# Kernel tuning notes

Measured on AMD Instinct MI355X. Metric: run time of the kernel, lower is better.

## Reference

```python
import math
import jax
import jax.numpy as jnp
from jax import lax
import numpy as np

D_MODEL = 1024
BATCH = 2
SEQ = 8192
DEPTH = 2

N_META = 16
BLOCK = 128
META_PAD = BLOCK - N_META
ROPE_THETA = 10000.0
LN_EPS = 1e-5
NEG = -1e30

DA_HEADS = 4
DA_DIM = 64
WB_HEADS = 8
WB_KV = 2
WB_DIM = 64
WINDOW = 128
MC_HEADS = 4
MC_QK = 128
MC_V = 128
CONV_W = 3
N_BRANCH = 3
BRANCH_W = 512
N_GROUPS = 4
EXP_PER_GROUP = 8
N_EXPERTS = N_GROUPS * EXP_PER_GROUP
TOP_K = 2
D_EXPERT = 512

A_Q = DA_HEADS * 2 * DA_DIM
A_K = DA_HEADS * 2 * DA_DIM
A_V = DA_HEADS * 2 * DA_DIM
B_Q = WB_HEADS * WB_DIM
B_K = WB_KV * WB_DIM
B_V = WB_KV * WB_DIM
C_Q = MC_HEADS * MC_QK
C_K = MC_HEADS * MC_QK
C_V = MC_HEADS * MC_V
C_O = MC_HEADS * MC_V
C_G = 4 * MC_HEADS
GATE_W = N_BRANCH * D_MODEL
SPLITS = (A_Q, A_K, A_V, B_Q, B_K, B_V, C_Q, C_K, C_V, C_O, C_G, GATE_W)
D_IN = sum(SPLITS)


F32 = jnp.float32


def layer_norm(x, g, b):
    x32 = x.astype(F32)
    mu = x32.mean(-1, keepdims=True)
    var = jnp.square(x32 - mu).mean(-1, keepdims=True)
    return ((x32 - mu) * lax.rsqrt(var + LN_EPS) * g.astype(F32) + b.astype(F32)).astype(x.dtype)


def rope_tables(length, dim):
    pos = jnp.arange(length, dtype=F32)
    inv = 1.0 / (ROPE_THETA ** (jnp.arange(0, dim, 2, dtype=F32) / dim))
    ang = pos[:, None] * inv[None, :]
    return jnp.cos(ang), jnp.sin(ang)


def apply_rope(x, cos, sin):
    shape = (cos.shape[0],) + (1,) * (x.ndim - 3) + (cos.shape[1],)
    c = cos.reshape(shape).astype(x.dtype)
    s = sin.reshape(shape).astype(x.dtype)
    x1, x2 = jnp.split(x, 2, axis=-1)
    return jnp.concatenate([x1 * c - x2 * s, x2 * c + x1 * s], axis=-1)


def pad_front(x, n, value=0.0):
    return jnp.pad(x, [(0, 0), (n, 0)] + [(0, 0)] * (x.ndim - 2), constant_values=value)


def diff_attention(q, k, v, lam, lam_init, norm_g):
    bsz, length = q.shape[:2]
    qp = pad_front(q, META_PAD)
    nb = qp.shape[1] // BLOCK
    qb = qp.reshape(bsz, nb, BLOCK, DA_HEADS, 2, DA_DIM).transpose(1, 0, 2, 3, 4, 5)
    scale = DA_DIM ** -0.5

    def one_block(qblk):
        s = jnp.einsum('bqhcd,bkhcd->bhcqk', qblk, k).astype(F32) * scale
        p = jax.nn.softmax(s, axis=-1)
        a = p[:, :, 0] - lam * p[:, :, 1]
        return jnp.einsum('bhqk,bkhe->bqhe', a.astype(v.dtype), v)

    o = lax.map(one_block, qb)
    o = o.transpose(1, 0, 2, 3, 4).reshape(bsz, nb * BLOCK, DA_HEADS, 2 * DA_DIM)[:, META_PAD:]
    o32 = o.astype(F32)
    o32 = o32 * lax.rsqrt(jnp.mean(jnp.square(o32), -1, keepdims=True) + LN_EPS) * norm_g.astype(F32) * (1.0 - lam_init)
    return o32.astype(v.dtype).reshape(bsz, length, A_V)


def windowed_gqa(q, k, v, sink):
    bsz, length = q.shape[:2]
    lp = length + META_PAD
    nb = lp // BLOCK
    grp = WB_HEADS // WB_KV
    qb = pad_front(q, META_PAD).reshape(bsz, nb, BLOCK, WB_KV, grp, WB_DIM)
    k_meta, v_meta = k[:, :N_META], v[:, :N_META]

    def band(t):
        tp = jnp.pad(t, [(0, 0), (META_PAD + BLOCK, BLOCK), (0, 0), (0, 0)])
        tp = tp.reshape(bsz, nb + 2, BLOCK, WB_KV, WB_DIM)
        return jnp.concatenate([tp[:, :-2], tp[:, 1:-1], tp[:, 2:]], axis=2)

    kb, vb = band(k), band(v)
    scale = WB_DIM ** -0.5
    s_band = jnp.einsum('bnqkgd,bnskd->bnkgqs', qb, kb).astype(F32) * scale
    s_meta = jnp.einsum('bnqkgd,bmkd->bnkgqm', qb, k_meta).astype(F32) * scale
    qidx = jnp.arange(nb)[:, None] * BLOCK + jnp.arange(BLOCK)[None, :]
    kidx = (jnp.arange(nb)[:, None] - 1) * BLOCK + jnp.arange(3 * BLOCK)[None, :]
    valid = ((kidx[:, None, :] >= BLOCK) & (kidx[:, None, :] < lp)
             & (jnp.abs(qidx[:, :, None] - kidx[:, None, :]) <= WINDOW))
    s_band = jnp.where(valid[None, :, None, None], s_band, NEG)
    s_sink = jnp.broadcast_to(sink.astype(F32).reshape(1, 1, WB_KV, grp, 1, 1), s_meta.shape[:-1] + (1,))
    p = jax.nn.softmax(jnp.concatenate([s_band, s_meta, s_sink], axis=-1), axis=-1)
    p_band = p[..., :3 * BLOCK].astype(v.dtype)
    p_meta = p[..., 3 * BLOCK:3 * BLOCK + N_META].astype(v.dtype)
    o = (jnp.einsum('bnkgqs,bnskd->bnqkgd', p_band, vb)
         + jnp.einsum('bnkgqm,bmkd->bnqkgd', p_meta, v_meta))
    return o.reshape(bsz, lp, B_Q)[:, META_PAD:]


def mlstm_direction(q, k, v, li, lf):
    bsz, lp, heads, dk = q.shape
    dv = v.shape[-1]
    nch = lp // BLOCK

    def chunks(t):
        return jnp.moveaxis(t.reshape((bsz, nch, BLOCK, heads) + t.shape[3:]), 3, 1)

    qc, kc, vc, lic, lfc = chunks(q), chunks(k), chunks(v), chunks(li), chunks(lf)
    b = jnp.cumsum(lfc, axis=-1)
    g = b[..., -1]
    a = g[..., None] - b + lic
    tril = jnp.tril(jnp.ones((BLOCK, BLOCK), dtype=bool))
    dmat = jnp.where(tril, b[..., :, None] - b[..., None, :] + lic[..., None, :], NEG)

    def step(carry, inp):
        c_st, n_st, m_st = carry
        k_i, v_i, a_i, g_i = inp
        m_new = jnp.maximum(g_i + m_st, a_i.max(-1))
        decay = jnp.exp(g_i + m_st - m_new)
        w = jnp.exp(a_i - m_new[..., None])
        c_new = decay[..., None, None] * c_st + jnp.einsum('bhc,bhcd,bhce->bhde', w, k_i, v_i)
        n_new = decay[..., None] * n_st + jnp.einsum('bhc,bhcd->bhd', w, k_i)
        return (c_new, n_new, m_new), (c_st, n_st, m_st)

    init = (jnp.zeros((bsz, heads, dk, dv), F32), jnp.zeros((bsz, heads, dk), F32), jnp.zeros((bsz, heads), F32))
    xs = (jnp.moveaxis(kc, 2, 0), jnp.moveaxis(vc, 2, 0), jnp.moveaxis(a, 2, 0), jnp.moveaxis(g, 2, 0))
    _, (c_prev, n_prev, m_prev) = lax.scan(step, init, xs)
    c_prev = jnp.moveaxis(c_prev, 0, 2)
    n_prev = jnp.moveaxis(n_prev, 0, 2)
    m_prev = jnp.moveaxis(m_prev, 0, 2)
    inter_log = b + m_prev[..., None]
    m_t = jnp.maximum(inter_log, dmat.max(-1))
    inter = jnp.exp(inter_log - m_t)
    s = jnp.einsum('bhncd,bhnsd->bhncs', qc, kc) * jnp.exp(dmat - m_t[..., None])
    num = inter[..., None] * jnp.einsum('bhncd,bhnde->bhnce', qc, c_prev) + jnp.einsum('bhncs,bhnse->bhnce', s, vc)
    den = inter * jnp.einsum('bhncd,bhnd->bhnc', qc, n_prev) + s.sum(-1)
    h = num / jnp.maximum(jnp.abs(den), jnp.exp(-m_t))[..., None]
    return jnp.moveaxis(h, 1, 3).reshape(bsz, lp, heads, dv)


def mlstm_mixer(cq, ck, cv, co, cg, conv_w, conv_b, gate_b, norm_g):
    bsz, length, _ = cq.shape
    qk = jnp.concatenate([cq, ck], axis=-1)
    qk = lax.conv_general_dilated(qk, conv_w[:, None, :].astype(qk.dtype), (1,), [(CONV_W // 2, CONV_W // 2)],
                                  dimension_numbers=('NWC', 'WIO', 'NWC'), feature_group_count=C_Q + C_K)
    qk = jax.nn.silu(qk + conv_b.astype(qk.dtype)).astype(F32)
    q = qk[..., :C_Q].reshape(bsz, length, MC_HEADS, MC_QK)
    k = qk[..., C_Q:].reshape(bsz, length, MC_HEADS, MC_QK) * (MC_QK ** -0.5)
    v = cv.astype(F32).reshape(bsz, length, MC_HEADS, MC_V)
    gates = (cg.astype(F32) + gate_b.astype(F32)).reshape(bsz, length, 4, MC_HEADS)
    li_f = gates[:, :, 0]
    lf_f = jax.nn.log_sigmoid(gates[:, :, 1])
    li_b = gates[:, :, 2]
    lf_b = jax.nn.log_sigmoid(gates[:, :, 3])
    qp, kp, vp = pad_front(q, META_PAD), pad_front(k, META_PAD), pad_front(v, META_PAD)
    h_f = mlstm_direction(qp, kp, vp, pad_front(li_f, META_PAD, NEG), pad_front(lf_f, META_PAD))

    def flip(t):
        return jnp.flip(t, axis=1)

    h_b = flip(mlstm_direction(flip(qp), flip(kp), flip(vp),
                               flip(pad_front(li_b, META_PAD, NEG)), flip(pad_front(lf_b, META_PAD))))
    h = h_f[:, META_PAD:] + h_b[:, META_PAD:]
    mu = h.mean(-1, keepdims=True)
    var = jnp.square(h - mu).mean(-1, keepdims=True)
    hn = (h - mu) * lax.rsqrt(var + LN_EPS) * norm_g.astype(F32).reshape(MC_HEADS, MC_V)
    return (hn.reshape(bsz, length, C_V) * jax.nn.sigmoid(co.astype(F32))).astype(cq.dtype)


def token_mixer(h, cos, sin, lam_init, w_in, conv_w, conv_b, gate_b, lam_q1, lam_k1, lam_q2, lam_k2,
                diff_g, sink, mlstm_g, w_branch, w_out):
    bsz, length, _ = h.shape
    z = h @ w_in
    cuts = np.cumsum(SPLITS)[:-1].tolist()
    aq, ak, av, bq, bk, bv, cq, ck, cv, co, cg, gz = jnp.split(z, cuts, axis=-1)
    qa = apply_rope(aq.reshape(bsz, length, DA_HEADS, 2, DA_DIM), cos, sin)
    ka = apply_rope(ak.reshape(bsz, length, DA_HEADS, 2, DA_DIM), cos, sin)
    va = av.reshape(bsz, length, DA_HEADS, 2 * DA_DIM)
    lam = (jnp.exp(jnp.sum(lam_q1.astype(F32) * lam_k1.astype(F32)))
           - jnp.exp(jnp.sum(lam_q2.astype(F32) * lam_k2.astype(F32))) + lam_init)
    out_a = diff_attention(qa, ka, va, lam, lam_init, diff_g)
    qb = apply_rope(bq.reshape(bsz, length, WB_HEADS, WB_DIM), cos, sin)
    kb = apply_rope(bk.reshape(bsz, length, WB_KV, WB_DIM), cos, sin)
    vb = bv.reshape(bsz, length, WB_KV, WB_DIM)
    out_b = windowed_gqa(qb, kb, vb, sink)
    out_c = mlstm_mixer(cq, ck, cv, co, cg, conv_w, conv_b, gate_b, mlstm_g)
    gates = jax.nn.sigmoid(gz.reshape(bsz, length, N_BRANCH, D_MODEL))
    merged = (gates[:, :, 0] * (out_a @ w_branch[0])
              + gates[:, :, 1] * (out_b @ w_branch[1])
              + gates[:, :, 2] * (out_c @ w_branch[2]))
    return merged @ w_out


def hier_moe(h, w_rg, b_rg, w_re, b_re, w_gate, w_up, w_down):
    bsz, length, dm = h.shape
    n_tok = bsz * length
    xf = h.reshape(n_tok, dm)
    g_logits = (xf @ w_rg).astype(F32) + b_rg.astype(F32)
    g_prob = jax.nn.softmax(g_logits, axis=-1)
    g_sel = jnp.argmax(g_logits, axis=-1)
    p_grp = jnp.max(g_prob, axis=-1)
    e_logits = ((xf @ w_re).astype(F32) + b_re.astype(F32)).reshape(n_tok, N_GROUPS, EXP_PER_GROUP)
    e_logits = e_logits[jnp.arange(n_tok), g_sel]
    top_v, top_i = lax.top_k(e_logits, TOP_K)
    w_tok = jax.nn.softmax(top_v, axis=-1) * p_grp[:, None]
    expert = g_sel[:, None].astype(jnp.int32) * EXP_PER_GROUP + top_i.astype(jnp.int32)
    n_assign = n_tok * TOP_K
    n_blocks = -(-(n_assign + N_EXPERTS * (BLOCK - 1)) // BLOCK)
# ... rest of the reference not shown
```

## Files before the change

kernel.hip:

```cpp
#include <hip/hip_runtime.h>
#include <stdint.h>

#define DI __device__ __forceinline__
typedef unsigned short bf16_t;
typedef __attribute__((ext_vector_type(8))) short bf16x8;
typedef __attribute__((ext_vector_type(16))) float f32x16;
typedef __attribute__((ext_vector_type(2))) float f32x2;
typedef __attribute__((ext_vector_type(4))) float f32x4;
typedef __attribute__((ext_vector_type(4))) unsigned u32x4;
typedef __attribute__((ext_vector_type(2))) unsigned u32x2;
typedef __attribute__((ext_vector_type(2))) __bf16 bf16x2v;
#define MFMA32(a, b, c) __builtin_amdgcn_mfma_f32_32x32x16_bf16((a), (b), (c), 0, 0, 0)

constexpr int NB = 2, SEQ = 8192, NMETA = 16, L = 8208, T = NB * L, TP = 16512, D = 1024;
constexpr int DIN = 7440, DINP = 7680;
constexpr int LPAD = 8320, NCH = 65, MPAD = 112, LK = 8256;
constexpr int NEXP = 32, CAP = 2 * T, HROWS = 2 * T + NEXP * 256;
constexpr int NT = 256;
constexpr int CSTR = 64;
constexpr float LN_EPS = 1e-5f;
constexpr float NEGF = -1e30f;
constexpr int SMEM_TQ = 65536 + 4096 + 64;
constexpr float ALPHA = 1.41421356237309515f;
constexpr float QSCALE = 0.125f * 1.44269504088896341f;
// ... 862 lines not shown
  _Pragma("unroll") for (int i = 0; i < 8; ++i) {
    f32x2 x = mk2(s[2 * i], s[2 * i + 1]) - mk2(m, m);
    x.x = fexp2(x.x); x.y = fexp2(x.y);
    s[2 * i] = x.x; s[2 * i + 1] = x.y;
    rs2 += x;
  }
  ls += rs2.x + rs2.y;
  p0 = packfrag(s, 0); p1 = packfrag(s, 1);
}
constexpr int DA_PART = 2 * 4 * 16 * 64 + 256;
DI void dattn_item(const Params& P, int l, int it, bool part, char* smem) {
  const int tid = otid(), lane = tid & 63, w = tid >> 6, lr = lane & 31, lh = lane >> 5;
  const int bh = it & 7, jq = it >> 3;
  const int q0 = part ? 8192 : jq * 128 + 32 * w;
  const int qi = min(q0 + lr, L - 1);
  constexpr int NTILE = (L + 63) / 64;
  const int t0 = part ? 2 * jq : 0, t1 = part ? (jq == 63 ? NTILE : 2 * jq + 2) : NTILE;
  bf16x8 qf[2][4];
  _Pragma("unroll") for (int c = 0; c < 2; ++c) _Pragma("unroll") for (int ks = 0; ks < 4; ++ks)
    qf[c][ks] = ldfrag(P.qa + ((size_t)(bh * 2 + c) * L + qi) * 64 + 16 * ks + 8 * lh);
  f32x16 O[2][4];
  float m[2], ls[2];
  _Pragma("unroll") for (int c = 0; c < 2; ++c) {
    f32x16 s = zero16();
    const bf16_t* kp = P.ka + ((size_t)(bh * 2 + c) * L + t0 * 64 + kswap(lr)) * 64 + 8 * lh;
    _Pragma("unroll") for (int ks = 0; ks < 4; ++ks) s = MFMA32(ldfrag(kp + 16 * ks), qf[c][ks], s);
    float mx = s[0];
    _Pragma("unroll") for (int r = 1; r < 16; ++r) mx = fmaxf(mx, s[r]);
    m[c] = xmax32(mx); ls[c] = 0.f;
    _Pragma("unroll") for (int d = 0; d < 4; ++d) O[c][d] = zero16();
  }
  const unsigned vk = (unsigned)((w * 8 + (lane >> 3)) * 128 + (((lane & 7) ^ (4 * (w & 1) + (lane >> 4))) << 4));
  const unsigned vv = (unsigned)((w * 8 + (lane >> 3)) * (LK * 2) + (((lane & 7) ^ (4 * (w & 1) + (lane >> 4))) << 4));
  __syncthreads();
  dattn_issue(P, bh, t0 * 64, smem + (t0 & 1) * DA_STAGE, vk, vv, w);
  for (int t = t0; t < t1; ++t) {
    __syncthreads();
    if (t + 1 < t1) dattn_issue(P, bh, (t + 1) * 64, smem + ((t + 1) & 1) * DA_STAGE, vk, vv, w);
    const char* st = smem + (t & 1) * DA_STAGE;
    _Pragma("unroll") for (int kb = 0; kb < 2; ++kb) {
      if (part && ((((t - t0) * 2 + kb) & 3) != w)) continue;
      bf16x8 pf[2][2];
      _Pragma("unroll") for (int c = 0; c < 2; ++c) {
        f32x16 s;
        _Pragma("unroll") for (int r = 0; r < 16; ++r) s[r] = -m[c];
        const int krow = kb * 32 + kswap(lr);
        const char* kp = st + c * 8192 + krow * 128;
        _Pragma("unroll") for (int ks = 0; ks < 4; ++ks) s = MFMA32(*(const bf16x8*)(kp + (((2 * ks + lh) ^ swz(krow)) << 4)), qf[c][ks], s);
        if (t == NTILE - 1) {
          _Pragma("unroll") for (int r = 0; r < 16; ++r) if (t * 64 + kb * 32 + keyoff(r, lh) >= L) s[r] = -3.0e38f;
        }
        float mx = s[0];
        _Pragma("unroll") for (int r = 1; r < 16; ++r) mx = fmaxf(mx, s[r]);
        if (__any(mx > DA_THR)) {
          asm volatile("; rare: move the softmax reference" ::: "memory");
          const float dlt = fmaxf(xmax32(mx), 0.f);
          const float al = fexp2(-dlt);
          m[c] += dlt; ls[c] *= al;
          _Pragma("unroll") for (int d = 0; d < 4; ++d) _Pragma("unroll") for (int r = 0; r < 16; ++r) O[c][d][r] *= al;
          _Pragma("unroll") for (int r = 0; r < 16; ++r) s[r] -= dlt;
        }
        float rsum = 0.f;
        _Pragma("unroll") for (int r = 0; r < 16; ++r) { const float pv = fexp2(s[r]); s[r] = pv; rsum += pv; }
        ls[c] += rsum;
        pf[c][0] = packfrag(s, 0); pf[c][1] = packfrag(s, 1);
      }
      _Pragma("unroll") for (int d = 0; d < 4; ++d) {
        const int vrow = 32 * d + lr;
        const char* vp = st + 16384 + vrow * 128;
        const bf16x8 v0 = *(const bf16x8*)(vp + (((kb * 4 + lh) ^ swz(vrow)) << 4));
        const bf16x8 v1 = *(const bf16x8*)(vp + (((kb * 4 + 2 + lh) ^ swz(vrow)) << 4));
        _Pragma("unroll") for (int c = 0; c < 2; ++c) { O[c][d] = MFMA32(v0, pf[c][0], O[c][d]); O[c][d] = MFMA32(v1, pf[c][1], O[c][d]); }
      }
    }
  }
  _Pragma("unroll") for (int c = 0; c < 2; ++c) ls[c] = xsum32(ls[c]);
  if (part) {
    dattn_merge4(O, m, ls, smem, lane, w);
    if (w == 0) {
      float* pb = (float*)P.merged + (size_t)it * DA_PART + lane;
      _Pragma("unroll") for (int c = 0; c < 2; ++c) {
        _Pragma("unroll") for (int d = 0; d < 4; ++d) {
          float* pp = pb + (c * 4 + d) * 1024;
          asm volatile("" : "+v"(pp));
          _Pragma("unroll") for (int r = 0; r < 16; ++r) pp[r * 64] = O[c][d][r];
        }
        pb[8192 + c * 64] = m[c]; pb[8192 + 128 + c * 64] = ls[c];
      }
    }
    return;
  }
  dattn_finish(P, l, bh, q0, O, ls, lr, lh);
}
DI void da_qk(f32x16& s, const char* st, int c, int kb, int lr, int lh, const bf16x8 (&qf)[4]) {
  s = zero16();
  const int krow = kb * 32 + kswap(lr);
  const char* kp = st + c * 8192 + krow * 128;
  _Pragma("unroll") for (int ks = 0; ks < 4; ++ks) s = MFMA32(*(const bf16x8*)(kp + (((2 * ks + lh) ^ swz(krow)) << 4)), qf[ks], s);
}
DI void dattn_item8(const Params& P, int l, int it, char* smem_wg) {
  int tid = rtid(); asm volatile("" : "+v"(tid));
  const int lane = tid & 63, w = __builtin_amdgcn_readfirstlane(tid >> 6), g = w & 3, c = w >> 2, lr = lane & 31, lh = lane >> 5;
  const int bh = it & 7, jq = it >> 3;
  const int q0 = jq * 128 + 32 * g;
  constexpr int NT8 = (L + 127) / 128;
  bf16x8 qf[4];
  _Pragma("unroll") for (int ks = 0; ks < 4; ++ks) qf[ks] = ldfrag(P.qa + ((size_t)(bh * 2 + c) * L + q0 + lr) * 64 + 16 * ks + 8 * lh);
  f32x16 O[4];
  float m, ls = 0.f;
  {
    f32x16 s = zero16();
    const bf16_t* kp = P.ka + ((size_t)(bh * 2 + c) * L + kswap(lr)) * 64 + 8 * lh;
    _Pragma("unroll") for (int ks = 0; ks < 4; ++ks) s = MFMA32(ldfrag(kp + 16 * ks), qf[ks], s);
    float mx = s[0];
    _Pragma("unroll") for (int r = 1; r < 16; ++r) mx = fmaxf(mx, s[r]);
    m = xmax32(mx);
    _Pragma("unroll") for (int d = 0; d < 4; ++d) O[d] = zero16();
  }
  const unsigned vk = (unsigned)((g * 8 + (lane >> 3)) * 128 + (((lane & 7) ^ (4 * (g & 1) + (lane >> 4))) << 4));
  const unsigned vv = (unsigned)((g * 8 + (lane >> 3)) * (LK * 2) + (((lane & 7) ^ (4 * (g & 1) + (lane >> 4))) << 4));
  constexpr int ST8 = 2 * DA_STAGE;
  __syncthreads();
  dattn_issue(P, bh, c * 64, smem_wg + c * DA_STAGE, vk, vv, g);
  for (int t = 0; t < NT8; ++t) {
    __syncthreads();
    if (t + 1 < NT8) dattn_issue(P, bh, (t + 1) * 128 + c * 64, smem_wg + ((t + 1) & 1) * ST8 + c * DA_STAGE, vk, vv, g);
    const char* stt = smem_wg + (t & 1) * ST8;
    f32x16 S[4];
    _Pragma("unroll") for (int b = 0; b < 4; ++b) da_qk(S[b], stt + (b >> 1) * DA_STAGE, c, b & 1, lr, lh, qf);
    if (t == NT8 - 1) {
      asm volatile("; last key tile: mask" ::: "memory");
      _Pragma("unroll") for (int b = 0; b < 4; ++b) _Pragma("unroll") for (int r = 0; r < 16; ++r) if (t * 128 + b * 32 + keyoff(r, lh) >= L) S[b][r] = -3.0e38f;
    }
    float mx = S[0][0];
    _Pragma("unroll") for (int b = 0; b < 4; ++b) _Pragma("unroll") for (int r = 0; r < 16; ++r) mx = fmaxf(mx, S[b][r]);
    if (__any(mx - m > DA_THR)) {
      asm volatile("; rare: move the softmax reference" ::: "memory");
      const float dlt = fmaxf(xmax32(mx) - m, 0.f);
      const float al = fexp2(-dlt);
      m += dlt; ls *= al;
      _Pragma("unroll") for (int d = 0; d < 4; ++d) _Pragma("unroll") for (int r = 0; r < 16; ++r) O[d][r] *= al;
    }
    f32x2 rs2 = mk2(0.f, 0.f);
    const f32x2 mm = mk2(m, m);
    _Pragma("unroll") for (int h2 = 0; h2 < 2; ++h2) {
      bf16x8 pf[2][2];
      _Pragma("unroll") for (int kb = 0; kb < 2; ++kb) {
        f32x16& s = S[2 * h2 + kb];
        _Pragma("unroll") for (int i = 0; i < 8; ++i) {
          f32x2 x = mk2(s[2 * i], s[2 * i + 1]) - mm;
          x.x = fexp2(x.x); x.y = fexp2(x.y);
          s[2 * i] = x.x; s[2 * i + 1] = x.y;
          rs2 += x;
        }
        pf[kb][0] = packfrag(s, 0); pf[kb][1] = packfrag(s, 1);
      }
      const char* st = stt + h2 * DA_STAGE;
      _Pragma("unroll") for (int kb = 0; kb < 2; ++kb) _Pragma("unroll") for (int d = 0; d < 4; ++d) {
        const int vrow = 32 * d + lr;
        const char* vp = st + 16384 + vrow * 128;
        const bf16x8 v0 = *(const bf16x8*)(vp + (((kb * 4 + lh) ^ swz(vrow)) << 4));
        const bf16x8 v1 = *(const bf16x8*)(vp + (((kb * 4 + 2 + lh) ^ swz(vrow)) << 4));
        O[d] = MFMA32(v0, pf[kb][0], O[d]); O[d] = MFMA32(v1, pf[kb][1], O[d]);
      }
    }
    ls += rs2.x + rs2.y;
  }
  ls = xsum32(ls);
  float* xf = (float*)smem_wg + g * 4096;
  __syncthreads();
  if (c == 1) {
    const float i1 = P.lam[l] / ls;
    _Pragma("unroll") for (int d = 0; d < 4; ++d) _Pragma("unroll") for (int r = 0; r < 16; ++r) xf[(d * 16 + r) * 64 + lane] = O[d][r] * i1;
  }
  __syncthreads();
  if (c == 0) {
    const int b = bh >> 2, hh = bh & 3;
    const float omli = P.lam[2 + l], i0 = 1.f / ls;
    float ss = 0.f;
    _Pragma("unroll") for (int d = 0; d < 4; ++d) _Pragma("unroll") for (int r = 0; r < 16; ++r) { const float o = O[d][r] * i0 - xf[(d * 16 + r) * 64 + lane]; O[d][r] = o; ss += o * o; }
    ss = xsum32(ss);
    const float rs = rsqrtf(ss * (1.f / 128.f) + LN_EPS);
    const size_t tok = (size_t)b * L + q0 + lr;
    _Pragma("unroll") for (int d = 0; d < 4; ++d) _Pragma("unroll") for (int rg = 0; rg < 4; ++rg) {
      const int dv = 32 * d + 8 * rg + 4 * lh;
      const f32x4 g4 = *(const f32x4*)(P.diff_g + l * 128 + dv);
      u32x2 ou;
      ou.x = pk2(O[d][4 * rg + 0] * rs * g4.x * omli, O[d][4 * rg + 1] * rs * g4.y * omli);
      ou.y = pk2(O[d][4 * rg + 2] * rs * g4.z * omli, O[d][4 * rg + 3] * rs * g4.w * omli);
      *(u32x2*)(P.oa + tok * 512 + hh * 128 + dv) = ou;
    }
  }
}
DI void dattn_item16(const Params& P, int l, int it, char* smem_wg) {
  int tid = rtid(); asm volatile("" : "+v"(tid));
  const int lane = tid & 63, w = __builtin_amdgcn_readfirstlane(tid >> 6), w4 = w & 3, ih = w >> 2, lr = lane & 31, lh = lane >> 5;
  const int bh = it & 7, jq = it >> 3;
  const int q0 = jq * 256 + 32 * w;
  constexpr int NTILE = (L + 63) / 64;
  bf16x8 qf[2][4];
  _Pragma("unroll") for (int c = 0; c < 2; ++c) _Pragma("unroll") for (int ks = 0; ks < 4; ++ks)
    qf[c][ks] = ldfrag(P.qa + ((size_t)(bh * 2 + c) * L + q0 + lr) * 64 + 16 * ks + 8 * lh);
  f32x16 O[2][4];
  float m[2], ls[2];
  _Pragma("unroll") for (int c = 0; c < 2; ++c) {
    f32x16 s = zero16();
    const bf16_t* kp = P.ka + ((size_t)(bh * 2 + c) * L + kswap(lr)) * 64 + 8 * lh;
    _Pragma("unroll") for (int ks = 0; ks < 4; ++ks) s = MFMA32(ldfrag(kp + 16 * ks), qf[c][ks], s);
    float mx = s[0];
    _Pragma("unroll") for (int r = 1; r < 16; ++r) mx = fmaxf(mx, s[r]);
    m[c] = xmax32(mx); ls[c] = 0.f;
    _Pragma("unroll") for (int d = 0; d < 4; ++d) O[c][d] = zero16();
  }
  const unsigned sw16 = (unsigned)(((lane & 7) ^ (4 * (w4 & 1) + (lane >> 4))) << 4);
  const char* gsrc = ih == 0 ? (const char*)(P.ka + (size_t)(bh * 2) * L * 64) + (size_t)(w4 * 8 + (lane >> 3)) * 128 + sw16
                             : (const char*)(P.vaT + (size_t)bh * 128 * LK) + (size_t)(w4 * 8 + (lane >> 3)) * (LK * 2) + sw16;
#define DA16_ISSUE(t_, st_) _Pragma("unroll") for (int i_ = 0; i_ < 4; ++i_) { \
    const char* src_ = ih == 0 ? gsrc + (size_t)(t_) * (64 * 128) + (size_t)(i_ >> 1) * (L * 128) + (i_ & 1) * 4096 : gsrc + (size_t)(t_) * 128 + (size_t)i_ * 32 * LK * 2; \
    __builtin_amdgcn_global_load_lds((const unsigned*)src_, (lds_u32*)(smem_wg + (st_) * DA_STAGE + ((ih * 4 + i_) * 4 + w4) * 1024), 16, 0, 0); }
  __syncthreads();
  DA16_ISSUE(0, 0)
  for (int t = 0; t < NTILE; ++t) {
    __syncthreads();
    if (t + 1 < NTILE) { DA16_ISSUE(t + 1, (t + 1) & 1) }
    const char* st = smem_wg + (t & 1) * DA_STAGE;
    _Pragma("unroll") for (int kb = 0; kb < 2; ++kb) {
      bf16x8 pf[2][2];
      _Pragma("unroll") for (int c = 0; c < 2; ++c) {
        f32x16 s;
        _Pragma("unroll") for (int r = 0; r < 16; ++r) s[r] = -m[c];
        const int krow = kb * 32 + kswap(lr);
        const char* kp = st + c * 8192 + krow * 128;
        _Pragma("unroll") for (int ks = 0; ks < 4; ++ks) s = MFMA32(*(const bf16x8*)(kp + (((2 * ks + lh) ^ swz(krow)) << 4)), qf[c][ks], s);
        if (t == NTILE - 1) {
          _Pragma("unroll") for (int r = 0; r < 16; ++r) if (t * 64 + kb * 32 + keyoff(r, lh) >= L) s[r] = -3.0e38f;
        }
        float mx = s[0];
        _Pragma("unroll") for (int r = 1; r < 16; ++r) mx = fmaxf(mx, s[r]);
        if (__any(mx > DA_THR)) {
          asm volatile("; rare: move the softmax reference" ::: "memory");
          const float dlt = fmaxf(xmax32(mx), 0.f);
          const float al = fexp2(-dlt);
          m[c] += dlt; ls[c] *= al;
          _Pragma("unroll") for (int d = 0; d < 4; ++d) _Pragma("unroll") for (int r = 0; r < 16; ++r) O[c][d][r] *= al;
          _Pragma("unroll") for (int r = 0; r < 16; ++r) s[r] -= dlt;
        }
        float rsum = 0.f;
        _Pragma("unroll") for (int r = 0; r < 16; ++r) { const float pv = fexp2(s[r]); s[r] = pv; rsum += pv; }
        ls[c] += rsum;
        pf[c][0] = packfrag(s, 0); pf[c][1] = packfrag(s, 1);
      }
      _Pragma("unroll") for (int d = 0; d < 4; ++d) {
        const int vrow = 32 * d + lr;
        const char* vp = st + 16384 + vrow * 128;
        const bf16x8 v0 = *(const bf16x8*)(vp + (((kb * 4 + lh) ^ swz(vrow)) << 4));
        const bf16x8 v1 = *(const bf16x8*)(vp + (((kb * 4 + 2 + lh) ^ swz(vrow)) << 4));
        _Pragma("unroll") for (int c = 0; c < 2; ++c) { O[c][d] = MFMA32(v0, pf[c][0], O[c][d]); O[c][d] = MFMA32(v1, pf[c][1], O[c][d]); }
      }
    }
  }
#undef DA16_ISSUE
  _Pragma("unroll") for (int c = 0; c < 2; ++c) ls[c] = xsum32(ls[c]);
  dattn_finish(P, l, bh, q0, O, ls, lr, lh);
}
DI void dattn_combine(const Params& P, int l, int bh, char* smem) {
  const int tid = otid(), lane = tid & 63, w = tid >> 6, lr = lane & 31, lh = lane >> 5;
  f32x16 O[2][4];
  float m[2], ls[2];
  __syncthreads();
  for (int k = 0; k < 16; ++k) {
    const float* pb = (const float*)P.merged + (size_t)(bh + 8 * (w * 16 + k)) * DA_PART + lane;
    _Pragma("unroll") for (int c = 0; c < 2; ++c) {
      const float mb = pb[8192 + c * 64], lb = pb[8192 + 128 + c * 64];
      float fa, fb;
      if (k == 0) { m[c] = mb; ls[c] = lb; fa = 0.f; fb = 1.f; }
      else { const float M = fmaxf(m[c], mb); fa = fexp2(m[c] - M); fb = fexp2(mb - M); ls[c] = ls[c] * fa + lb * fb; m[c] = M; }
      _Pragma("unroll") for (int d = 0; d < 4; ++d) {
        const float* pp = pb + (c * 4 + d) * 1024;
        asm volatile("" : "+v"(pp));
        _Pragma("unroll") for (int r = 0; r < 16; ++r) {
          const float ov = pp[r * 64];
          O[c][d][r] = k == 0 ? ov : O[c][d][r] * fa + ov * fb;
        }
      }
    }
  }
  dattn_merge4(O, m, ls, smem, lane, w);
  if (w == 0) dattn_finish(P, l, bh, 8192, O, ls, lr, lh);
}

DI void swa_item(const Params& P, int l, int it, char* smem) {
  const int tid = otid(), lane = tid & 63, w = tid >> 6, lr = lane & 31, lh = lane >> 5;
  const int NQT = (L + 31) / 32;
  const int bk = it / NQT, qt = it % NQT, b = bk >> 1, kv = bk & 1, hq = kv * 4 + w;
  const int q0 = qt * 32;
  const int qi = min(q0 + lr, L - 1);
  bf16x8 qf[4];
  _Pragma("unroll") for (int ks = 0; ks < 4; ++ks) qf[ks] = ldfrag(P.qb + ((size_t)(b * 8 + hq) * L + qi) * 64 + 16 * ks + 8 * lh);
  f32x16 O[2]; O[0] = zero16(); O[1] = zero16();
  float m = P.sink[l * 8 + hq] * 1.44269504088896341f, ls = 1.f;
  const bf16_t* kbase = P.kb + (size_t)(b * 2 + kv) * L * 64;
  const bf16_t* vbase = P.vbT + (size_t)(b * 2 + kv) * 64 * LK;
  const int qpos = q0 + lr;
  char* wk = smem + w * 16384;
  char* wv = wk + 8192;
  bf16x8 tk[2][2][4], tv[2][2][4];
#define SWA_LDK(dst, bi_) { const int k1_ = (bi_) == 0 ? 0 : q0 - 160 + 32 * (bi_); \
    _Pragma("unroll") for (int i = 0; i < 4; ++i) { const int krow_ = min(max(k1_ + 8 * i + (lane >> 3), 0), L - 1); dst[i] = ldfrag(kbase + (size_t)krow_ * 64 + (lane & 7) * 8); } }
#define SWA_LDV(dst, bi_) { const int k0_ = (bi_) == 0 ? 0 : q0 - 160 + 32 * (bi_); const int kc0_ = min(max(k0_, 0), LK - 32); \
    _Pragma("unroll") for (int i = 0; i < 4; ++i) dst[i] = ldfrag(vbase + (size_t)(16 * i + (lane >> 2)) * LK + kc0_ + (lane & 3) * 8); }
  SWA_LDK(tk[0][0], 0) SWA_LDK(tk[0][1], 1) SWA_LDV(tv[0][0], 0) SWA_LDV(tv[0][1], 1)
  __builtin_amdgcn_sched_barrier(0);
  _Pragma("unroll") for (int pr = 0; pr < 5; ++pr) {
    const int cp = pr & 1;
    _Pragma("unroll") for (int x = 0; x < 2; ++x) _Pragma("unroll") for (int i = 0; i < 4; ++i) {
      const int r = 8 * i + (lane >> 3);
      *(bf16x8*)(wk + x * 4096 + r * 128 + ((((lane & 7)) ^ swz(r)) << 4)) = tk[cp][x][i];
      const int rv = 16 * i + (lane >> 2);
      *(bf16x8*)(wv + x * 4096 + rv * 64 + ((((lane & 3)) ^ ((rv >> 2) & 3)) << 4)) = tv[cp][x][i];
    }
    __builtin_amdgcn_sched_barrier(0);
    if (pr + 1 < 5) { SWA_LDK(tk[cp ^ 1][0], 2 * pr + 2) SWA_LDK(tk[cp ^ 1][1], 2 * pr + 3) SWA_LDV(tv[cp ^ 1][0], 2 * pr + 2) SWA_LDV(tv[cp ^ 1][1], 2 * pr + 3) }
    __builtin_amdgcn_sched_barrier(0);
    f32x16 s[2];
    _Pragma("unroll") for (int x = 0; x < 2; ++x) {
      s[x] = zero16();
      const int krow = kswap(lr);
      _Pragma("unroll") for (int ks = 0; ks < 4; ++ks) s[x] = MFMA32(*(const bf16x8*)(wk + x * 4096 + krow * 128 + (((2 * ks + lh) ^ swz(krow)) << 4)), qf[ks], s[x]);
    }
    float mx = -3.0e38f;
    _Pragma("unroll") for (int x = 0; x < 2; ++x) {
      const int bi = 2 * pr + x;
      const int k0 = bi == 0 ? 0 : q0 - 160 + 32 * bi;
      _Pragma("unroll") for (int r = 0; r < 16; ++r) {
        const int kj = k0 + keyoff(r, lh);
        bool ok;
        if (bi == 0) ok = kj < NMETA;
        else ok = kj >= NMETA && kj < L && kj >= qpos - 128 && kj <= qpos + 128;
        const float v = ok ? s[x][r] : -3.0e38f;
        s[x][r] = v; mx = fmaxf(mx, v);
      }
    }
    mx = xmax32(mx);
    const float mn = fmaxf(m, mx);
    const float al = fexp2(m - mn);
    float rsum = 0.f;
    _Pragma("unroll") for (int x = 0; x < 2; ++x) _Pragma("unroll") for (int r = 0; r < 16; ++r) { const float pv = fexp2(s[x][r] - mn); s[x][r] = pv; rsum += pv; }
    rsum = xsum32(rsum);
    ls = ls * al + rsum; m = mn;
    _Pragma("unroll") for (int d = 0; d < 2; ++d) _Pragma("unroll") for (int r = 0; r < 16; ++r) O[d][r] *= al;
    _Pragma("unroll") for (int x = 0; x < 2; ++x) {
      const bf16x8 p0 = packfrag(s[x], 0), p1 = packfrag(s[x], 1);
      _Pragma("unroll") for (int d = 0; d < 2; ++d) {
        const int vrow = 32 * d + lr;
        const char* vp = wv + x * 4096 + vrow * 64;
        const int sx = (vrow >> 2) & 3;
        O[d] = MFMA32(*(const bf16x8*)(vp + ((lh ^ sx) << 4)), p0, O[d]);
        O[d] = MFMA32(*(const bf16x8*)(vp + (((2 + lh) ^ sx) << 4)), p1, O[d]);
      }
    }
    __builtin_amdgcn_sched_barrier(0);
  }
#undef SWA_LDK
#undef SWA_LDV
  if (qpos < L) {
    const float inv = 1.f / ls;
    const size_t tok = (size_t)b * L + qpos;
    _Pragma("unroll") for (int d = 0; d < 2; ++d) _Pragma("unroll") for (int rg = 0; rg < 4; ++rg) {
      const int dv = 32 * d + 8 * rg + 4 * lh;
      u32x2 ou;
      ou.x = pk2(O[d][4 * rg + 0] * inv, O[d][4 * rg + 1] * inv);
      ou.y = pk2(O[d][4 * rg + 2] * inv, O[d][4 * rg + 3] * inv);
      *(u32x2*)(P.ob + tok * 512 + hq * 64 + dv) = ou;
    }
  }
}

constexpr int P3_MT = TP / 128, P3_NT = D / 128;
DI void tail_reduce(const f32x16& acc, char* smem_wg, int w, int lane, float (&v)[2]) {
  float* red = (float*)smem_wg;
  __syncthreads();
  _Pragma("unroll") for (int r = 0; r < 16; ++r) red[(w * 16 + r) * 64 + lane] = acc[r];
  __syncthreads();
  _Pragma("unroll") for (int j = 0; j < 2; ++j) {
    float s = 0.f;
    _Pragma("unroll") for (int x = 0; x < 8; ++x) s += red[(x * 16 + 2 * w + j) * 64 + lane];
    v[j] = s;
  }
  __syncthreads();
}
DI void p3a_tail(const Params& P, char* smem_wg, int wg) {
  int tid = rtid(); asm volatile("" : "+v"(tid));
  const int lane = tid & 63, w = tid >> 6, lr = lane & 31, lh = lane >> 5;
  const int n0 = 32 * wg, k0 = 64 * w + 8 * lh;
  f32x16 tot = zero16();
  _Pragma("unroll 1") for (int br = 0; br < 3; ++br) {
    const bf16_t* A = P.oa + ((size_t)br * TP + 16384 + lr) * 512 + k0;
    const bf16_t* B = P.w_br_t + ((size_t)br * 1024 + n0 + lr) * 512 + k0;
    f32x16 part = zero16();
    _Pragma("unroll") for (int ks = 0; ks < 4; ++ks) part = MFMA32(ldfrag(A + 16 * ks), ldfrag(B + 16 * ks), part);
    _Pragma("unroll") for (int r = 0; r < 16; ++r) tot[r] += bf2f(P.gz[(size_t)(16384 + crow(r, lh)) * 3072 + br * 1024 + n0 + lr]) * part[r];
  }
  float v[2];
  tail_reduce(tot, smem_wg, w, lane, v);
  _Pragma("unroll") for (int j = 0; j < 2; ++j) P.merged[(size_t)(16384 + crow(2 * w + j, lh)) * D + n0 + lr] = f2bf(v[j]);
}
DI void p3b_tail(const Params& P, char* smem_wg, int wg) {
  int tid = rtid(); asm volatile("" : "+v"(tid));
  const int lane = tid & 63, w = tid >> 6, lr = lane & 31, lh = lane >> 5;
  const int n0 = 32 * wg, k0 = 128 * w + 8 * lh;
  const bf16_t* A = P.merged + (size_t)(16384 + lr) * D + k0;
  const bf16_t* B = P.w_out_t + (size_t)(n0 + lr) * D + k0;
  f32x16 acc = zero16();
  _Pragma("unroll") for (int ks = 0; ks < 8; ++ks) acc = MFMA32(ldfrag(A + 16 * ks), ldfrag(B + 16 * ks), acc);
  float v[2];
  tail_reduce(acc, smem_wg, w, lane, v);
  _Pragma("unroll") for (int j = 0; j < 2; ++j) { float* hp = P.h + (size_t)(16384 + crow(2 * w + j, lh)) * D + n0 + lr; *hp = ALPHA * (*hp) + v[j]; }
}
struct SchedP3a {
  static constexpr bool GATHER = false;
  const char* A; const char* B; int G, c;
  DI bool next(int i, g8::Unit& u) const {
    const int ti = i / 3, br = i - 3 * ti; int pm, pn;
    if (!g8::grid_unit(ti, G, c, 64, 4, pm, pn)) return false;
    u.pm = pm; u.pn = pn; u.tag = br;
    u.a = A + ((size_t)br * TP + (size_t)pm * 256) * 512 * 2; u.b = B + ((size_t)br * 1024 + (size_t)pn * 256) * 512 * 2; return true;
  }
  DI void arows(const g8::Unit&, int, unsigned (&)[2]) const {}
};
struct EpiP3a {
  static constexpr bool PERM = true;
  const bf16_t* gz; bf16_t* merged;
  DI bool keep(const g8::Unit& u) const { return u.tag < 2; }
  DI void operator()(g8::f32x4 (&acc)[2][2][4][2], const g8::Unit& u, int wr, int wc, int fr, int fq) const {
    const int br = u.tag;
    const bf16_t* g0 = gz + (size_t)(u.pm * 256 + 64 * wr + fr) * 3072 + br * 1024 + u.pn * 256 + 32 * wc + 8 * fq;
    _Pragma("unroll") for (int ai = 0; ai < 2; ++ai) {
      u32x4 ga[4][2], gb[4][2];
      _Pragma("unroll") for (int m = 0; m < 4; ++m) _Pragma("unroll") for (int bj = 0; bj < 2; ++bj) ga[m][bj] = *(const u32x4*)(g0 + (size_t)(128 * ai + 16 * m) * 3072 + 128 * bj);
      if (br < 2) {
        _Pragma("unroll") for (int m = 0; m < 4; ++m) _Pragma("unroll") for (int bj = 0; bj < 2; ++bj) gb[m][bj] = *(const u32x4*)(g0 + (size_t)(128 * ai + 16 * m) * 3072 + 128 * bj + 1024);
        __builtin_amdgcn_sched_barrier(0);
        _Pragma("unroll") for (int m = 0; m < 4; ++m) _Pragma("unroll") for (int bj = 0; bj < 2; ++bj) {
          const u32x4 a = ga[m][bj], b = gb[m][bj];
          acc[ai][bj][m][0][0] *= bflo(a.x) * frcp(bflo(b.x)); acc[ai][bj][m][0][1] *= bfhi(a.x) * frcp(bfhi(b.x));
          acc[ai][bj][m][0][2] *= bflo(a.y) * frcp(bflo(b.y)); acc[ai][bj][m][0][3] *= bfhi(a.y) * frcp(bfhi(b.y));
          acc[ai][bj][m][1][0] *= bflo(a.z) * frcp(bflo(b.z)); acc[ai][bj][m][1][1] *= bfhi(a.z) * frcp(bfhi(b.z));
          acc[ai][bj][m][1][2] *= bflo(a.w) * frcp(bflo(b.w)); acc[ai][bj][m][1][3] *= bfhi(a.w) * frcp(bfhi(b.w));
        }
      } else {
        __builtin_amdgcn_sched_barrier(0);
        _Pragma("unroll") for (int m = 0; m < 4; ++m) _Pragma("unroll") for (int bj = 0; bj < 2; ++bj) {
          const u32x4 a = ga[m][bj];
          u32x4 o;
          o.x = pk2(acc[ai][bj][m][0][0] * bflo(a.x), acc[ai][bj][m][0][1] * bfhi(a.x)); o.y = pk2(acc[ai][bj][m][0][2] * bflo(a.y), acc[ai][bj][m][0][3] * bfhi(a.y));
          o.z = pk2(acc[ai][bj][m][1][0] * bflo(a.z), acc[ai][bj][m][1][1] * bfhi(a.z)); o.w = pk2(acc[ai][bj][m][1][2] * bflo(a.w), acc[ai][bj][m][1][3] * bfhi(a.w));
          *(u32x4*)(merged + (size_t)(u.pm * 256 + 128 * ai + 64 * wr + 16 * m + fr) * D + u.pn * 256 + 128 * bj + 32 * wc + 8 * fq) = o;
        }
      }
      __builtin_amdgcn_sched_barrier(0);
    }
  }
};
DI void phase_p3a(const Params& P, int l, char* smem, char* smem_wg, int bid, int nblk) {
  if ((bid >> 1) < 32) p3a_tail(P, smem_wg, bid >> 1);
  {
    SchedP3a S; S.A = (const char*)P.oa; S.B = (const char*)P.w_br_t; S.G = nblk >> 1; S.c = bid >> 1;
    EpiP3a E; E.gz = P.gz; E.merged = P.merged;
    g8::gemm_phase((g8::lds_u8*)smem_wg, 512, S, E);
  }
}
struct SchedP3b {
  static constexpr bool GATHER = false;
  const char* A; const char* B; int G, c;
  DI bool next(int i, g8::Unit& u) const { int pm, pn; if (!g8::grid_unit(i, G, c, 64, 4, pm, pn)) return false; u.pm = pm; u.pn = pn; u.tag = 0; u.a = A + (size_t)pm * 256 * D * 2; u.b = B + (size_t)pn * 256 * D * 2; return true; }
  DI void arows(const g8::Unit&, int, unsigned (&)[2]) const {}
};
struct EpiP3b {
  static constexpr bool PERM = false;
  float* h;
  DI bool keep(const g8::Unit&) const { return false; }
  DI void operator()(g8::f32x4 (&acc)[2][2][4][2], const g8::Unit& u, int wr, int wc, int fr, int fq) const {
    float* h0 = h + (size_t)(u.pm * 256 + 64 * wr + fr) * D + u.pn * 256 + 32 * wc + 4 * fq;
    _Pragma("unroll") for (int ai = 0; ai < 2; ++ai) {
      g8::f32x4 hv[4][2][2];
      _Pragma("unroll") for (int m = 0; m < 4; ++m) _Pragma("unroll") for (int bj = 0; bj < 2; ++bj) _Pragma("unroll") for (int n = 0; n < 2; ++n)
        hv[m][bj][n] = *(const g8::f32x4*)(h0 + (size_t)(128 * ai + 16 * m) * D + 128 * bj + 16 * n);
      __builtin_amdgcn_sched_barrier(0);
      _Pragma("unroll") for (int m = 0; m < 4; ++m) _Pragma("unroll") for (int bj = 0; bj < 2; ++bj) _Pragma("unroll") for (int n = 0; n < 2; ++n)
        *(g8::f32x4*)(h0 + (size_t)(128 * ai + 16 * m) * D + 128 * bj + 16 * n) = ALPHA * hv[m][bj][n] + acc[ai][bj][m][n];
      __builtin_amdgcn_sched_barrier(0);
    }
  }
};
DI void phase_p3b(const Params& P, int l, char* smem, char* smem_wg, int bid, int nblk) {
  if ((bid >> 1) < 32) p3b_tail(P, smem_wg, bid >> 1);
  {
    SchedP3b S; S.A = (const char*)P.merged; S.B = (const char*)P.w_out_t; S.G = nblk >> 1; S.c = bid >> 1;
    EpiP3b E; E.h = P.h;
    g8::gemm_phase(( g8::lds_u8*)smem_wg, D, S, E);
  }
}

typedef __attribute__((ext_vector_type(4))) float f32x4v;
DI void phase_router_prep(const Params& P, int bid, int nblk) {
  const int gtid = bid * NT + otid(), gn = nblk * NT;
  for (int i = gtid; i < 2 * 64 * 3 * 64 * 4; i += gn) {
    const int sidx = i & 3, lane = (i >> 2) & 63, n = (i >> 8) % 3, chunk = ((i >> 8) / 3) & 63, l = (i >> 8) / 192;
    const int c = 16 * chunk + 4 * (lane >> 4) + sidx, j = lane & 15;
    float wv = 0.f;
    if (n < 2) wv = P.w_re[((size_t)l * D + c) * 32 + 16 * n + j];
    else if (j < 4) wv = P.w_rg[((size_t)l * D + c) * 4 + j];
    P.rwp[i] = wv * P.ln1_g[l * D + c];
  }
  const int wv_ = gtid >> 6, lane = gtid & 63;
  if (wv_ < 2 * 36) {
    const int l = wv_ / 36, o = wv_ % 36;
    float sg = 0.f, sb = 0.f;
    for (int c = lane; c < D; c += 64) {
      const float wv = o < 32 ? P.w_re[((size_t)l * D + c) * 32 + o] : P.w_rg[((size_t)l * D + c) * 4 + o - 32];
      sg += P.ln1_g[l * D + c] * wv; sb += P.ln1_b[l * D + c] * wv;
    }
    sg = wave_sum(sg); sb = wave_sum(sb);
    if (lane == 0) { P.rgb[(l * 2 + 0) * 48 + o] = sg; P.rgb[(l * 2 + 1) * 48 + o] = sb + (o < 32 ? P.b_re[l * 32 + o] : P.b_rg[l * 4 + o - 32]); }
  }
}
DI void phase_p4(const Params& P, int l, char* smem, int bid, int nblk) {
  const int tid = otid(), lane = tid & 63, w = tid >> 6, wv = (bid * NT + tid) >> 6, nwv = (nblk * NT) >> 6;
  float* raw = (float*)smem + w * 768;
  const f32x4* wp = (const f32x4*)P.rwp + (size_t)l * 64 * 3 * 64 + lane;
  const int nrb = min(nblk, (T / 16 + 3) / 4), nwr = nrb * 4;
  for (int wt = bid < nrb ? bid * 4 + w : T / 16; wt < T / 16; wt += nwr) {
    const int t0 = wt * 16;
    f32x4v acc[3];
    _Pragma("unroll") for (int n = 0; n < 3; ++n) { acc[n][0] = 0.f; acc[n][1] = 0.f; acc[n][2] = 0.f; acc[n][3] = 0.f; }
    const float* xa = P.h + (size_t)(t0 + (lane & 15)) * D + 4 * (lane >> 4);
    f32x4 A0[4], B0[4][3], A1[4], B1[4][3];
    float s1 = 0.f, s2 = 0.f;
#define P4_LOAD(Ab, Bb, c0) _Pragma("unroll") for (int u = 0; u < 4; ++u) { Ab[u] = *(const f32x4*)(xa + 16 * ((c0) + u)); \
      _Pragma("unroll") for (int n = 0; n < 3; ++n) Bb[u][n] = wp[(((c0) + u) * 3 + n) * 64]; }
#define P4_MMA(Ab, Bb) _Pragma("unroll") for (int u = 0; u < 4; ++u) { const f32x4 a = Ab[u]; \
      s1 += (a.x + a.y) + (a.z + a.w); s2 += (a.x * a.x + a.y * a.y) + (a.z * a.z + a.w * a.w); \
      _Pragma("unroll") for (int n = 0; n < 3; ++n) acc[n] = __builtin_amdgcn_mfma_f32_16x16x4f32(a.x, Bb[u][n].x, acc[n], 0, 0, 0); \
      _Pragma("unroll") for (int n = 0; n < 3; ++n) acc[n] = __builtin_amdgcn_mfma_f32_16x16x4f32(a.y, Bb[u][n].y, acc[n], 0, 0, 0); \
      _Pragma("unroll") for (int n = 0; n < 3; ++n) acc[n] = __builtin_amdgcn_mfma_f32_16x16x4f32(a.z, Bb[u][n].z, acc[n], 0, 0, 0); \
      _Pragma("unroll") for (int n = 0; n < 3; ++n) acc[n] = __builtin_amdgcn_mfma_f32_16x16x4f32(a.w, Bb[u][n].w, acc[n], 0, 0, 0); }
    P4_LOAD(A0, B0, 0)
    _Pragma("unroll 1") for (int ch = 0; ch < 64; ch += 8) {
      P4_LOAD(A1, B1, ch + 4)
      __builtin_amdgcn_sched_barrier(0);
      P4_MMA(A0, B0)
      __builtin_amdgcn_sched_barrier(0);
      if (ch + 8 < 64) { P4_LOAD(A0, B0, ch + 8) }
      __builtin_amdgcn_sched_barrier(0);
      P4_MMA(A1, B1)
      __builtin_amdgcn_sched_barrier(0);
    }
#undef P4_LOAD
#undef P4_MMA
    s1 += sxor<16>(s1); s2 += sxor<16>(s2); s1 = xsum32(s1); s2 = xsum32(s2);
    const float mu_r = s1 * (1.f / 1024.f), rs_r = rsqrtf(fmaxf(s2 * (1.f / 1024.f) - mu_r * mu_r, 0.f) + LN_EPS);
    WT_FENCE();
    _Pragma("unroll") for (int r = 0; r < 4; ++r) {
      const int tok = 4 * (lane >> 4) + r, j = lane & 15;
      raw[tok * 40 + j] = acc[0][r]; raw[tok * 40 + 16 + j] = acc[1][r];
      if (j < 4) raw[tok * 40 + 32 + j] = acc[2][r];
    }
    if (lane < 16) { raw[640 + 2 * lane] = mu_r; raw[640 + 2 * lane + 1] = rs_r; }
    WT_FENCE();
    f32x4 gg[4], bb[4];
    _Pragma("unroll") for (int i = 0; i < 4; ++i) { gg[i] = ((const f32x4*)(P.ln1_g + l * D))[lane + 64 * i]; bb[i] = ((const f32x4*)(P.ln1_b + l * D))[lane + 64 * i]; }
    _Pragma("unroll 1") for (int q0 = 0; q0 < 16; q0 += 4) {
      f32x4 v[4][4];
      _Pragma("unroll") for (int j = 0; j < 4; ++j) _Pragma("unroll") for (int i = 0; i < 4; ++i) v[j][i] = ((const f32x4*)(P.h + (size_t)(t0 + q0 + j) * D))[lane + 64 * i];
      __builtin_amdgcn_sched_barrier(0);
      _Pragma("unroll") for (int j = 0; j < 4; ++j) {
        const float mu = raw[640 + 2 * (q0 + j)], rs = raw[640 + 2 * (q0 + j) + 1];
        _Pragma("unroll") for (int i = 0; i < 4; ++i) {
          v[j][i].x = (v[j][i].x - mu) * rs * gg[i].x + bb[i].x; v[j][i].y = (v[j][i].y - mu) * rs * gg[i].y + bb[i].y;
          v[j][i].z = (v[j][i].z - mu) * rs * gg[i].z + bb[i].z; v[j][i].w = (v[j][i].w - mu) * rs * gg[i].w + bb[i].w;
        }
        store_row(v[j], P.h + (size_t)(t0 + q0 + j) * D, P.hb + (size_t)(t0 + q0 + j) * D, lane);
      }
    }
    WT_FENCE();
    if (lane < 16) {
      const int t = t0 + lane;
      const float mu = raw[640 + 2 * lane], rs = raw[640 + 2 * lane + 1];
      const float* G = P.rgb + (l * 2) * 48; const float* Bc = G + 48;
      float gl[4];
      _Pragma("unroll") for (int g = 0; g < 4; ++g) gl[g] = rs * (raw[lane * 40 + 32 + g] - mu * G[32 + g]) + Bc[32 + g];
      int gs = 0; float gm = gl[0];
      for (int g = 1; g < 4; ++g) if (gl[g] > gm) { gm = gl[g]; gs = g; }
      float den = 0.f;
      _Pragma("unroll") for (int g = 0; g < 4; ++g) den += expf(gl[g] - gm);
      const float pg = 1.f / den;
      float el[8];
      _Pragma("unroll") for (int e = 0; e < 8; ++e) el[e] = rs * (raw[lane * 40 + gs * 8 + e] - mu * G[gs * 8 + e]) + Bc[gs * 8 + e];
      int i1 = 0; float v1 = el[0];
      for (int e = 1; e < 8; ++e) if (el[e] > v1) { v1 = el[e]; i1 = e; }
      int i2 = -1; float v2 = -3.0e38f;
      _Pragma("unroll") for (int e = 0; e < 8; ++e) if (e != i1 && el[e] > v2) { v2 = el[e]; i2 = e; }
      if (i2 < 0) i2 = (i1 + 1) & 7;
      const float ex = expf(v2 - v1);
      const float w1 = pg / (1.f + ex), w2 = pg * ex / (1.f + ex);
      const int e1 = gs * 8 + i1, e2 = gs * 8 + i2;
      const int r1 = atomicAdd(P.counts + e1 * CSTR, 1), r2 = atomicAdd(P.counts + e2 * CSTR, 1);
      P.tok_slot[2 * t] = e1 * CAP + r1; P.tok_slot[2 * t + 1] = e2 * CAP + r2;
      P.tok_w[2 * t] = w1; P.tok_w[2 * t + 1] = w2;
      P.slot_tok[(size_t)e1 * CAP + r1] = t; P.slot_tok[(size_t)e2 * CAP + r2] = t;
    }
  }
}

DI bool moe_unit(const int* counts, int i, int G, int c, int& e, int& mi, int& pn, int& cnt, int& hs) {
  int tot = 0;
  for (int x = 0; x < NEXP; ++x) tot += (counts[x * CSTR] + 255) >> 8;
  const int U = tot * 4, g = i * G + c;
  if (g >= U) return false;
  const int q = U / 8, r = U % 8, xcd = g % 8, off = g / 8;
  const int idx = (xcd < r ? xcd * (q + 1) : r * (q + 1) + (xcd - r) * q) + off;
  const int mt = idx >> 2; pn = idx & 3;
  int acc = 0; e = 0; mi = 0; cnt = 0; hs = 0;
  for (int x = 0; x < NEXP; ++x) {
    const int cx = counts[x * CSTR], n = (cx + 255) >> 8;
    if (mt < acc + n) { e = x; mi = mt - acc; cnt = cx; hs = acc * 256; return true; }
    acc += n;
  }
  return false;
}
constexpr int MOE_TAB = 131072 + 512, MOE_MAXU = 8;
DI void moe_table(const int* counts, int G, int c, char* smem_wg) {
  const int tid = rtid();
  __syncthreads();
  if (tid < MOE_MAXU) {
    int e = 0, mi = 0, pn = 0, cnt = 0, hs = 0;
    const bool ok = moe_unit(counts, tid, G, c, e, mi, pn, cnt, hs);
    int* tb = (int*)(smem_wg + MOE_TAB) + tid * 8;
    tb[0] = ok ? 1 : 0; tb[1] = e; tb[2] = mi; tb[3] = pn; tb[4] = cnt; tb[5] = hs;
  }
  __syncthreads();
}
DI bool moe_next(int i, int& e, int& mi, int& pn, int& cnt, int& hs) {
  if (i >= MOE_MAXU) return false;
  const LAS_I* tb = (const LAS_I*)(size_t)(MOE_TAB + i * 32);
  const int ok = __builtin_amdgcn_readfirstlane(tb[0]);
  e = __builtin_amdgcn_readfirstlane(tb[1]); mi = __builtin_amdgcn_readfirstlane(tb[2]); pn = __builtin_amdgcn_readfirstlane(tb[3]);
  cnt = __builtin_amdgcn_readfirstlane(tb[4]); hs = __builtin_amdgcn_readfirstlane(tb[5]);
  return ok != 0;
}
struct SchedP5a {
  static constexpr bool GATHER = true;
  const int* counts; const int* slot_tok; const char* hb; const char* w; int G, c;
  DI bool next(int i, g8::Unit& u) const {
    int e, mi, pn, cnt, hs;
    if (!moe_next(i, e, mi, pn, cnt, hs)) return false;
    u.pm = hs + mi * 256; u.pn = pn; u.tag = e; u.x0 = e * CAP + mi * 256; u.x1 = cnt - mi * 256;
    u.a = hb; u.b = w + ((size_t)e * 1024 + (size_t)pn * 256) * D * 2; return true;
  }
  DI void arows(const g8::Unit& u, int R0, unsigned (&pk)[2]) const {
    const int* st = slot_tok + u.x0; const int lim = u.x1 - 1;
    const int t0 = st[min(R0, lim)], t1 = st[min(R0 + 64, lim)], t2 = st[min(R0 + 128, lim)], t3 = st[min(R0 + 192, lim)];
    pk[0] = (unsigned)t0 | ((unsigned)t1 << 16); pk[1] = (unsigned)t2 | ((unsigned)t3 << 16);
  }
};
struct EpiP5a {
  static constexpr bool PERM = true;
// ... 382 lines not shown
```

Measured before the change: 2.695 ms.

## Share K/V tiles across the four query-head waves in windowed attention

The four waves of a workgroup, each handling one query head of the same KV group, previously each loaded the full K/V window into private shared-memory slices. Now the waves split the load cooperatively, five rows each, into one shared buffer holding five key blocks, in two phases with workgroup barriers between them. This cuts global K/V traffic by about four times. In exchange it adds __syncthreads and processes one key block per online-softmax step instead of two, which doubles the max and sum reductions.

Measured after the change: 2.671 ms. About the same (-0.9%).

```diff
diff --git a/kernel.hip b/kernel.hip
--- a/kernel.hip
+++ b/kernel.hip
@@ -1188,67 +1188,62 @@
   const bf16_t* kbase = P.kb + (size_t)(b * 2 + kv) * L * 64;
   const bf16_t* vbase = P.vbT + (size_t)(b * 2 + kv) * 64 * LK;
   const int qpos = q0 + lr;
-  char* wk = smem + w * 16384;
-  char* wv = wk + 8192;
-  bf16x8 tk[2][2][4], tv[2][2][4];
-#define SWA_LDK(dst, bi_) { const int k1_ = (bi_) == 0 ? 0 : q0 - 160 + 32 * (bi_); \
-    _Pragma("unroll") for (int i = 0; i < 4; ++i) { const int krow_ = min(max(k1_ + 8 * i + (lane >> 3), 0), L - 1); dst[i] = ldfrag(kbase + (size_t)krow_ * 64 + (lane & 7) * 8); } }
-#define SWA_LDV(dst, bi_) { const int k0_ = (bi_) == 0 ? 0 : q0 - 160 + 32 * (bi_); const int kc0_ = min(max(k0_, 0), LK - 32); \
-    _Pragma("unroll") for (int i = 0; i < 4; ++i) dst[i] = ldfrag(vbase + (size_t)(16 * i + (lane >> 2)) * LK + kc0_ + (lane & 3) * 8); }
-  SWA_LDK(tk[0][0], 0) SWA_LDK(tk[0][1], 1) SWA_LDV(tv[0][0], 0) SWA_LDV(tv[0][1], 1)
+  char* sK = smem;
+  char* sV = smem + 5 * 4096;
+  bf16x8 ta[5], tb[5];
+#define SWA_LOAD(ph_) _Pragma("unroll") for (int i = 0; i < 5; ++i) { \
+    { const int rr_ = 40 * w + 8 * i + (lane >> 3), bb_ = rr_ >> 5, bi_ = 5 * (ph_) + bb_; const int k1_ = bi_ == 0 ? 0 : q0 - 160 + 32 * bi_; \
+      const int krow_ = min(max(k1_ + (rr_ & 31), 0), L - 1); ta[i] = ldfrag(kbase + (size_t)krow_ * 64 + (lane & 7) * 8); } \
+    { const int j_ = 5 * w + i, bb_ = j_ >> 2, bi_ = 5 * (ph_) + bb_; const int k0_ = bi_ == 0 ? 0 : q0 - 160 + 32 * bi_; const int kc0_ = min(max(k0_, 0), LK - 32); \
+      tb[i] = ldfrag(vbase + (size_t)(16 * (j_ & 3) + (lane >> 2)) * LK + kc0_ + (lane & 3) * 8); } }
+#define SWA_STORE() _Pragma("unroll") for (int i = 0; i < 5; ++i) { \
+    { const int rr_ = 40 * w + 8 * i + (lane >> 3), bb_ = rr_ >> 5, r_ = rr_ & 31; *(bf16x8*)(sK + bb_ * 4096 + r_ * 128 + (((lane & 7) ^ swz(r_)) << 4)) = ta[i]; } \
+    { const int j_ = 5 * w + i, bb_ = j_ >> 2, rv_ = 16 * (j_ & 3) + (lane >> 2); *(bf16x8*)(sV + bb_ * 4096 + rv_ * 64 + (((lane & 3) ^ ((rv_ >> 2) & 3)) << 4)) = tb[i]; } }
+  SWA_LOAD(0)
+  __syncthreads();
+  SWA_STORE()
+  __syncthreads();
+  SWA_LOAD(1)
   __builtin_amdgcn_sched_barrier(0);
-  _Pragma("unroll") for (int pr = 0; pr < 5; ++pr) {
-    const int cp = pr & 1;
-    _Pragma("unroll") for (int x = 0; x < 2; ++x) _Pragma("unroll") for (int i = 0; i < 4; ++i) {
-      const int r = 8 * i + (lane >> 3);
-      *(bf16x8*)(wk + x * 4096 + r * 128 + ((((lane & 7)) ^ swz(r)) << 4)) = tk[cp][x][i];
-      const int rv = 16 * i + (lane >> 2);
-      *(bf16x8*)(wv + x * 4096 + rv * 64 + ((((lane & 3)) ^ ((rv >> 2) & 3)) << 4)) = tv[cp][x][i];
-    }
-    __builtin_amdgcn_sched_barrier(0);
-    if (pr + 1 < 5) { SWA_LDK(tk[cp ^ 1][0], 2 * pr + 2) SWA_LDK(tk[cp ^ 1][1], 2 * pr + 3) SWA_LDV(tv[cp ^ 1][0], 2 * pr + 2) SWA_LDV(tv[cp ^ 1][1], 2 * pr + 3) }
-    __builtin_amdgcn_sched_barrier(0);
-    f32x16 s[2];
-    _Pragma("unroll") for (int x = 0; x < 2; ++x) {
-      s[x] = zero16();
-      const int krow = kswap(lr);
-      _Pragma("unroll") for (int ks = 0; ks < 4; ++ks) s[x] = MFMA32(*(const bf16x8*)(wk + x * 4096 + krow * 128 + (((2 * ks + lh) ^ swz(krow)) << 4)), qf[ks], s[x]);
-    }
-    float mx = -3.0e38f;
-    _Pragma("unroll") for (int x = 0; x < 2; ++x) {
-      const int bi = 2 * pr + x;
+  _Pragma("unroll") for (int ph = 0; ph < 2; ++ph) {
+    if (ph == 1) { __syncthreads(); SWA_STORE() __syncthreads(); }
+    _Pragma("unroll") for (int bb = 0; bb < 5; ++bb) {
+      const int bi = 5 * ph + bb;
       const int k0 = bi == 0 ? 0 : q0 - 160 + 32 * bi;
+      f32x16 s = zero16();
+      {
+        const int krow = kswap(lr);
+        _Pragma("unroll") for (int ks = 0; ks < 4; ++ks) s = MFMA32(*(const bf16x8*)(sK + bb * 4096 + krow * 128 + (((2 * ks + lh) ^ swz(krow)) << 4)), qf[ks], s);
+      }
+      float mx = -3.0e38f;
       _Pragma("unroll") for (int r = 0; r < 16; ++r) {
         const int kj = k0 + keyoff(r, lh);
         bool ok;
         if (bi == 0) ok = kj < NMETA;
         else ok = kj >= NMETA && kj < L && kj >= qpos - 128 && kj <= qpos + 128;
-        const float v = ok ? s[x][r] : -3.0e38f;
-        s[x][r] = v; mx = fmaxf(mx, v);
-      }
-    }
-    mx = xmax32(mx);
-    const float mn = fmaxf(m, mx);
-    const float al = fexp2(m - mn);
-    float rsum = 0.f;
-    _Pragma("unroll") for (int x = 0; x < 2; ++x) _Pragma("unroll") for (int r = 0; r < 16; ++r) { const float pv = fexp2(s[x][r] - mn); s[x][r] = pv; rsum += pv; }
-    rsum = xsum32(rsum);
-    ls = ls * al + rsum; m = mn;
-    _Pragma("unroll") for (int d = 0; d < 2; ++d) _Pragma("unroll") for (int r = 0; r < 16; ++r) O[d][r] *= al;
-    _Pragma("unroll") for (int x = 0; x < 2; ++x) {
-      const bf16x8 p0 = packfrag(s[x], 0), p1 = packfrag(s[x], 1);
+        const float v = ok ? s[r] : -3.0e38f;
+        s[r] = v; mx = fmaxf(mx, v);
+      }
+      mx = xmax32(mx);
+      const float mn = fmaxf(m, mx);
+      const float al = fexp2(m - mn);
+      float rsum = 0.f;
+      _Pragma("unroll") for (int r = 0; r < 16; ++r) { const float pv = fexp2(s[r] - mn); s[r] = pv; rsum += pv; }
+      rsum = xsum32(rsum);
+      ls = ls * al + rsum; m = mn;
+      _Pragma("unroll") for (int d = 0; d < 2; ++d) _Pragma("unroll") for (int r = 0; r < 16; ++r) O[d][r] *= al;
+      const bf16x8 p0 = packfrag(s, 0), p1 = packfrag(s, 1);
       _Pragma("unroll") for (int d = 0; d < 2; ++d) {
         const int vrow = 32 * d + lr;
-        const char* vp = wv + x * 4096 + vrow * 64;
+        const char* vp = sV + bb * 4096 + vrow * 64;
         const int sx = (vrow >> 2) & 3;
         O[d] = MFMA32(*(const bf16x8*)(vp + ((lh ^ sx) << 4)), p0, O[d]);
         O[d] = MFMA32(*(const bf16x8*)(vp + (((2 + lh) ^ sx) << 4)), p1, O[d]);
       }
     }
-    __builtin_amdgcn_sched_barrier(0);
-  }
-#undef SWA_LDK
-#undef SWA_LDV
+  }
+#undef SWA_LOAD
+#undef SWA_STORE
   if (qpos < L) {
     const float inv = 1.f / ls;
     const size_t tok = (size_t)b * L + qpos;
```
